# Kernel optimization log

Measured on AMD Instinct MI355X. Metric: run time of the kernel, lower is better.

The kernel has to match this reference:

```python
import functools
import jax, jax.numpy as jnp
from jax import lax
import numpy as np

D_MODEL = 1024
BATCH = 32
SEQ = 256
DEPTH = 2
DEC_BATCH = 2
DEC_SEQ = 1024
PAST_LEN = 256

GRID_W = 64
DH = 64
H_A = 8
KV_A = 2
H_B = 8
H_C = 8
H_D = 8
KV_D = 2
D_MIX_EVEN = (H_A + H_B) * DH
D_MIX_ODD = (H_C + H_D) * DH
D_FF = 2816
ADA_CHUNKS = 9
QBLOCK = 128
MLSTM_CHUNK = 64
NA_KH = 8
NA_KW = 16
NA_SLAB = 2 * NA_KW
SWA_WIN = 128
ROPE_THETA = 10000.0
ROPE_FREQS = DH // 4
ATTN_SCALE = DH ** -0.5
NEG_INF = -1e30
EPS = 1e-6
EVEN_SIZES = (H_A * DH, KV_A * DH, KV_A * DH, H_B * DH, H_B * DH, H_B * DH, 4 * H_B, H_B * DH)
ODD_SIZES = (H_C * DH, H_C * DH, H_C * DH, H_D * DH, KV_D * DH, KV_D * DH)


def rms_norm(x, g):
    xf = x.astype(jnp.float32)
    y = xf * lax.rsqrt(jnp.mean(xf * xf, axis=-1, keepdims=True) + EPS)
    return (y * g.astype(jnp.float32)).astype(x.dtype)


def modulate(h, shift, scale):
    return h * (1 + scale) + shift


def adaln(cond, w, b):
    m = jax.nn.silu(cond) @ w + b
    m = m.reshape(-1, 1, ADA_CHUNKS, D_MODEL)
    return [m[:, :, i] for i in range(ADA_CHUNKS)]


def swiglu(h, w_in, w_out):
    g, u = jnp.split(h @ w_in, 2, axis=-1)
    return (jax.nn.silu(g) * u) @ w_out


def split_cols(p, sizes):
    return jnp.split(p, np.cumsum(sizes)[:-1].tolist(), axis=-1)


def axial_rope(L, dtype):
    t = jnp.arange(L)
    pos = jnp.stack([t // GRID_W, t % GRID_W], axis=-1).astype(jnp.float32)
    freqs = ROPE_THETA ** (-jnp.arange(ROPE_FREQS, dtype=jnp.float32) / ROPE_FREQS)
    ang = (pos[:, :, None] * freqs).reshape(L, 2 * ROPE_FREQS)
    return jnp.cos(ang)[:, None, :].astype(dtype), jnp.sin(ang)[:, None, :].astype(dtype)


def apply_rope(x, cos, sin):
    x1, x2 = jnp.split(x, 2, axis=-1)
    return jnp.concatenate([x1 * cos - x2 * sin, x2 * cos + x1 * sin], axis=-1)


def attend_dense(q, k, v, sink=None):
    B, L, H, dh = q.shape
    KV = k.shape[2]
    G = H // KV
    nb = L // QBLOCK
    qb = q.reshape(B, nb, QBLOCK, KV, G, dh).swapaxes(0, 1)

    def block(qblk):
        s = jnp.einsum('bqkgd,bskd->bkgqs', qblk, k).astype(jnp.float32) * ATTN_SCALE
        if sink is None:
            p = jax.nn.softmax(s, axis=-1)
        else:
            sk = jnp.broadcast_to(sink.astype(jnp.float32).reshape(KV, G, 1, 1), s.shape[:-1] + (1,))
            p = jax.nn.softmax(jnp.concatenate([sk, s], axis=-1), axis=-1)[..., 1:]
        return jnp.einsum('bkgqs,bskd->bqkgd', p.astype(v.dtype), v)

    o = lax.map(block, qb)
    return o.swapaxes(0, 1).reshape(B, L, H * dh)


def swa_latent(q, k, v, k_ctx, v_ctx, sink):
    B, L, H, dh = q.shape
    KV = k.shape[2]
    G = H // KV
    nb = L // QBLOCK
    span = QBLOCK + 2 * SWA_WIN
    pad = ((0, 0), (SWA_WIN, SWA_WIN), (0, 0), (0, 0))
    kidx = jnp.arange(nb)[:, None] * QBLOCK + jnp.arange(span)[None, :]
    kb = jnp.pad(k, pad)[:, kidx]
    vb = jnp.pad(v, pad)[:, kidx]
    qb = q.reshape(B, nb, QBLOCK, KV, G, dh)
    s_loc = jnp.einsum('bnqkgd,bnskd->bnkgqs', qb, kb).astype(jnp.float32) * ATTN_SCALE
    qpos = jnp.arange(L).reshape(nb, QBLOCK)
    kpos = kidx - SWA_WIN
    ok = ((kpos[:, None, :] >= 0) & (kpos[:, None, :] < L)
          & (jnp.abs(kpos[:, None, :] - qpos[:, :, None]) <= SWA_WIN))
    s_loc = jnp.where(ok[None, :, None, None], s_loc, NEG_INF)
    s_ctx = jnp.einsum('bnqkgd,bskd->bnkgqs', qb, k_ctx).astype(jnp.float32) * ATTN_SCALE
    sk = jnp.broadcast_to(sink.astype(jnp.float32).reshape(1, 1, KV, G, 1, 1), s_ctx.shape[:-1] + (1,))
    p = jax.nn.softmax(jnp.concatenate([sk, s_ctx, s_loc], axis=-1), axis=-1).astype(v.dtype)
    P = k_ctx.shape[1]
    o = (jnp.einsum('bnkgqs,bskd->bnqkgd', p[..., 1:1 + P], v_ctx)
         + jnp.einsum('bnkgqs,bnskd->bnqkgd', p[..., 1 + P:], vb))
    return o.reshape(B, L, H * dh)


def na_latent(q, k, v, k_ctx, v_ctx, rpb):
    B, L, H, dh = q.shape
    rows = L // GRID_W
    kh = min(NA_KH, rows)
    ncb = GRID_W // NA_KW
    r = jnp.arange(rows)
    row_idx = jnp.clip(r - kh // 2, 0, rows - kh)[:, None] + jnp.arange(kh)[None, :]
    qcol = jnp.arange(GRID_W).reshape(ncb, NA_KW)
    col_idx = (jnp.clip(jnp.arange(ncb) * NA_KW - NA_KW // 2, 0, GRID_W - NA_SLAB)[:, None]
               + jnp.arange(NA_SLAB)[None, :])
    win_start = jnp.clip(qcol - NA_KW // 2, 0, GRID_W - NA_KW)
    col_ok = ((col_idx[:, None, :] >= win_start[..., None])
              & (col_idx[:, None, :] < win_start[..., None] + NA_KW))
    mask = jnp.broadcast_to(col_ok[:, :, None, :], (ncb, NA_KW, kh, NA_SLAB)).reshape(ncb, NA_KW, kh * NA_SLAB)
    gi = row_idx[:, None, :, None]
    gj = col_idx[None, :, None, :]
    kg = k.reshape(B, rows, GRID_W, H, dh)[:, gi, gj].reshape(B, rows, ncb, kh * NA_SLAB, H, dh)
    vg = v.reshape(B, rows, GRID_W, H, dh)[:, gi, gj].reshape(B, rows, ncb, kh * NA_SLAB, H, dh)
    qg = q.reshape(B, rows, ncb, NA_KW, H, dh)
    s_win = jnp.einsum('brnqhd,brnshd->brnhqs', qg, kg).astype(jnp.float32) * ATTN_SCALE
    dy = row_idx - r[:, None] + (NA_KH - 1)
    dx = jnp.clip(col_idx[:, None, :] - qcol[..., None] + (NA_KW - 1), 0, 2 * NA_KW - 2)
    bias = rpb.astype(jnp.float32)[:, dy[:, None, None, :, None], dx[None, :, :, None, :]]
    bias = bias.transpose(1, 2, 0, 3, 4, 5).reshape(rows, ncb, H, NA_KW, kh * NA_SLAB)
    s_win = jnp.where(mask[None, None, :, None], s_win + bias[None], NEG_INF)
    s_ctx = jnp.einsum('brnqhd,bshd->brnhqs', qg, k_ctx).astype(jnp.float32) * ATTN_SCALE
    p = jax.nn.softmax(jnp.concatenate([s_ctx, s_win], axis=-1), axis=-1).astype(v.dtype)
    P = k_ctx.shape[1]
    o = (jnp.einsum('brnhqs,bshd->brnqhd', p[..., :P], v_ctx)
         + jnp.einsum('brnhqs,brnshd->brnqhd', p[..., P:], vg))
    return o.reshape(B, L, H * dh)


def mlstm_scan(q, k, v, i_pre, f_pre, C0, n0, m0):
    B, L, H, dh = q.shape
    nc = L // MLSTM_CHUNK
    f32 = jnp.float32

    def chunks(a):
        return a.astype(f32).reshape((B, nc, MLSTM_CHUNK) + a.shape[2:]).swapaxes(0, 1)

    xs = (chunks(q), chunks(k) * (dh ** -0.5), chunks(v), chunks(i_pre),
          chunks(jax.nn.log_sigmoid(f_pre.astype(f32))))
    tri = jnp.tril(jnp.ones((MLSTM_CHUNK, MLSTM_CHUNK), dtype=bool))

    def step(carry, xc):
        C, n, m = carry
        qc, kc, vc, li, lf = xc
        li = li.swapaxes(1, 2)
        b = jnp.cumsum(lf.swapaxes(1, 2), axis=-1)
        d = jnp.where(tri, b[..., :, None] - b[..., None, :] + li[..., None, :], -jnp.inf)
        inter = b + m[..., None]
        mt = jnp.maximum(inter, d.max(axis=-1))
        w = jnp.exp(d - mt[..., None]) * jnp.einsum('bthd,bshd->bhts', qc, kc)
        w_inter = jnp.exp(inter - mt)
        num = (jnp.einsum('bhts,bshd->bhtd', w, vc)
               + w_inter[..., None] * jnp.einsum('bthk,bhkv->bhtv', qc, C))
        den = w.sum(axis=-1) + w_inter * jnp.einsum('bthk,bhk->bht', qc, n)
        h = num / jnp.maximum(jnp.abs(den), jnp.exp(-mt))[..., None]
        b_last = b[..., -1]
        dec = b_last[..., None] - b + li
        m_new = jnp.maximum(b_last + m, dec.max(axis=-1))
        ws = jnp.exp(dec - m_new[..., None])
        wc = jnp.exp(b_last + m - m_new)
        C_new = wc[..., None, None] * C + jnp.einsum('bhs,bshk,bshv->bhkv', ws, kc, vc)
        n_new = wc[..., None] * n + jnp.einsum('bhs,bshk->bhk', ws, kc)
        return (C_new, n_new, m_new), h.swapaxes(1, 2)

    (C, n, m), hs = lax.scan(step, (C0.astype(f32), n0.astype(f32), m0.astype(f32)), xs)
    return hs.swapaxes(0, 1).reshape(B, L, H, dh), C, n, m


def mlstm_bidir(qb, kb, vb, gates, ob, head_g, C0, n0, m0):
    B, L = qb.shape[:2]
    flip = lambda a: a[:, ::-1]
    hf, Cf, nf, mf = mlstm_scan(qb, kb, vb, gates[:, :, 0], gates[:, :, 1], C0[:, 0], n0[:, 0], m0[:, 0])
    hb, Cb, nb_, mb = mlstm_scan(flip(qb), flip(kb), flip(vb), flip(gates[:, :, 2]), flip(gates[:, :, 3]),
                                 C0[:, 1], n0[:, 1], m0[:, 1])
    h = (hf + flip(hb)).astype(qb.dtype)
    y = jax.nn.sigmoid(ob) * rms_norm(h, head_g.reshape(H_B, DH)).reshape(B, L, H_B * DH)
    return y, jnp.stack([Cf, Cb], axis=1), jnp.stack([nf, nb_], axis=1), jnp.stack([mf, mb], axis=1)


def even_project(h, w_in, qk_g, gate_b):
    B, L, _ = h.shape
    qa, ka, va, qb, kb, vb, gates, ob = split_cols(h @ w_in, EVEN_SIZES)
    qa = rms_norm(qa.reshape(B, L, H_A, DH), qk_g[0])
    ka = rms_norm(ka.reshape(B, L, KV_A, DH), qk_g[1])
    va = va.reshape(B, L, KV_A, DH)
    heads = lambda a: a.reshape(B, L, H_B, DH)
    gates = (gates + gate_b).reshape(B, L, 4, H_B)
    return qa, ka, va, heads(qb), heads(kb), heads(vb), gates, ob


def even_mixer_context(h, params):
    w_in, w_out, qk_g, gate_b, head_g = params
    B = h.shape[0]
    qa, ka, va, qb, kb, vb, gates, ob = even_project(h, w_in, qk_g, gate_b)
    ya = attend_dense(qa, ka, va)
    C0 = jnp.zeros((B, 2, H_B, DH, DH), jnp.float32)
    n0 = jnp.zeros((B, 2, H_B, DH), jnp.float32)
    m0 = jnp.zeros((B, 2, H_B), jnp.float32)
    yb, C, n, m = mlstm_bidir(qb, kb, vb, gates, ob, head_g, C0, n0, m0)
    return jnp.concatenate([ya, yb], axis=-1) @ w_out, (ka, va, C, n, m)


def even_mixer_latent(h, params, cache):
    w_in, w_out, qk_g, gate_b, head_g = params
    k_ctx, v_ctx, C0, n0, m0 = cache
    L = h.shape[1]
    qa, ka, va, qb, kb, vb, gates, ob = even_project(h, w_in, qk_g, gate_b)
    cos, sin = axial_rope(L, qa.dtype)
    qa, ka = apply_rope(qa, cos, sin), apply_rope(ka, cos, sin)
    ya = attend_dense(qa, jnp.concatenate([k_ctx.astype(ka.dtype), ka], axis=1),
                      jnp.concatenate([v_ctx.astype(va.dtype), va], axis=1))
    yb = mlstm_bidir(qb, kb, vb, gates, ob, head_g, C0, n0, m0)[0]
    return jnp.concatenate([ya, yb], axis=-1) @ w_out, ()

# ... rest of the reference not shown
```

## Files before the change

### kernel.hip

```cpp
#include <hip/hip_runtime.h>
#include <hip/hip_cooperative_groups.h>
#include <cstdio>
namespace cg = cooperative_groups;

#ifndef REP_MASK
#define REP_MASK 0
#endif
#ifndef SINGLE_LAUNCH
#define SINGLE_LAUNCH 1
#endif

typedef unsigned short u16;
typedef __attribute__((ext_vector_type(8))) short bf16x8;
typedef __attribute__((ext_vector_type(4))) float f32x4;
typedef __attribute__((ext_vector_type(4))) unsigned u32x4;
#define LAS __attribute__((address_space(3)))

constexpr int D = 1024, NCTX = 8192, MTOK = 10240;
constexpr int DFF = 2816, NFF = 5632;
constexpr int P0N = 2848, P0P = 3072, P1N = 2304;
constexpr int PSTR = 2944;
constexpr float EPS = 1e-6f;

enum { I_XP = 0, I_XS, I_C0K, I_C0V, I_SC, I_SN, I_SM, I_NAK, I_NAV, I_SWK, I_SWV, I_C, I_CCTX, I_NF,
// ... 169 lines not shown
  __syncthreads();
}

__device__ __forceinline__ int conv_units_of(int l, int kind) {
  return (kind == 0 || kind == 4) ? 1408 : ((kind == 1 || kind == 5) ? 704 : (kind == 3 ? 256 : (l ? 576 : 768)));
}
__device__ __forceinline__ void conv_job(CP p, int l, int kind, int tt, float* smh, int t, bool valid) {
  const float* mod = (const float*)(p->ws + OFF_MOD);
  float* bias = (float*)(p->ws + OFF_BIAS);
  const float* W; u16* Wt; int K, N, perm, ntn, which = -1;
  const int lb = l ? I_L1 : I_L0;
  if (kind == 0 || kind == 4) {
    const int f = kind == 4;
    W = p->in[lb + (f ? L_F2I : L_F1I)]; Wt = (u16*)(p->ws + OFF_WIN + (l * 2 + f) * SZ_WIN);
    K = 1024; N = NFF; perm = 1; ntn = 88; which = f ? 2 : 0;
  } else if (kind == 1 || kind == 5) {
    const int f = kind == 5;
    W = p->in[lb + (f ? L_F2O : L_F1O)]; Wt = (u16*)(p->ws + OFF_WOUT + (l * 2 + f) * SZ_WOUT);
    K = DFF; N = 1024; perm = 0; ntn = 16;
  } else if (kind == 2) {
    W = p->in[lb + L_MI]; Wt = (u16*)(p->ws + (l ? OFF_WMI1 : OFF_WMI0));
    K = 1024; N = l ? P1N : P0N; perm = 2; ntn = l ? 36 : 48; which = 1;
  } else {
    W = p->in[lb + L_MO]; Wt = (u16*)(p->ws + OFF_WMO + (size_t)l * D * D * 2);
    K = 1024; N = 1024; perm = 0; ntn = 16;
  }
  const int nt = tt % ntn, kt = tt / ntn;
  const bool wb = which >= 0;
  conv_tile(W, K, N, Wt, perm, kt, nt, smh, t, valid, wb ? mod + (l * 3) * 9216 + (3 * which) * 1024 : nullptr,
            wb ? bias + (size_t)((l * 3 + which) * 3) * NFF : nullptr);
}

__device__ __forceinline__ void conv_side_job(CP p, int side, int nwg, float* sm) {
  const int tid = get_tid(), half = tid >> 8, t = tid & 255;
  float* smh = sm + half * 8192;
  const int first = ((int)gridDim.x >= nwg + 32) ? nwg : 0;
  const int nb = (int)gridDim.x - first;
  if ((int)blockIdx.x < first) return;
  const int U = (side == 1) ? 3136 : 5056;
  for (int ub = ((int)blockIdx.x - first) * 2; ub < U; ub += nb * 2) {
    int u = ub + half;
    const bool valid = u < U;
    if (!valid) u = 0;
    int l, kind, tt;
    if (side == 1) {
      l = 0;
      if (u < 768) { kind = 2; tt = u; } else if (u < 1024) { kind = 3; tt = u - 768; }
      else if (u < 2432) { kind = 4; tt = u - 1024; } else { kind = 5; tt = u - 2432; }
    } else {
      l = 1;
      if (u < 1408) { kind = 0; tt = u; } else if (u < 2112) { kind = 1; tt = u - 1408; }
      else if (u < 2688) { kind = 2; tt = u - 2112; } else if (u < 2944) { kind = 3; tt = u - 2688; }
      else if (u < 4352) { kind = 4; tt = u - 2944; } else { kind = 5; tt = u - 4352; }
    }
    conv_job(p, l, kind, tt, smh, t, valid);
  }
}

__device__ __forceinline__ void prep_a_phase(CP p, float* sm) {
  const int tid = get_tid(), half = tid >> 8, t = tid & 255;
  float* smh = sm + half * 8192;
  constexpr int U_CONV = 704, U_ADA = 288, U_ROPE = 64;
  for (int ub = blockIdx.x * 2; ub < U_ADA; ub += gridDim.x * 2) {
    int u = ub + half;
    adaln_unit(p, u, smh, t, u < U_ADA);
  }
  for (int ub = blockIdx.x * 2; ub < U_CONV; ub += gridDim.x * 2) {
    int u = ub + half;
    bool valid = u < U_CONV;
    if (!valid) u = 0;
    conv_job(p, 0, 1, u, smh, t, valid);
  }
  for (int u = blockIdx.x; u < U_ROPE; u += gridDim.x) {
    int e = u * 512 + tid;
    int tk = e >> 5, i = e & 31;
    float pos = (i < 16) ? (float)(tk >> 6) : (float)(tk & 63);
    float fr = powf(10000.f, -(float)(i & 15) / 16.f);
    float ang = pos * fr;
    float* rc = (float*)(p->ws + OFF_ROPE);
    rc[e] = cosf(ang);
    rc[32768 + e] = sinf(ang);
  }
}

__device__ __forceinline__ void prep_b_phase(CP p, float* sm, const int dry) {
  const int tid = get_tid(), half = tid >> 8, t = tid & 255, lane = tid & 63, w = tid >> 6;
  float* smh = sm + half * 8192;
  const float* mod = (const float*)(p->ws + OFF_MOD);
  constexpr int U_CONV = 1408;
  for (int ub = blockIdx.x * 2; ub < U_CONV; ub += gridDim.x * 2) {
    int u = ub + half;
    bool valid = u < U_CONV;
    if (!valid) u = 0;
    conv_job(p, 0, 0, u, smh, t, valid);
  }
  {
    float* x = p->out + O_X;
    u16* xn = (u16*)(p->ws + OFF_XN);
    float* rowss = (float*)(p->ws + OFF_ROWSS);
    const float4* g = (const float4*)(p->in[I_L0 + L_NORM]);
    for (int row = blockIdx.x * 8 + w; row < MTOK; row += gridDim.x * 8) {
      const float4* src = (row < NCTX) ? (const float4*)(p->in[I_XP] + (size_t)row * D) : (const float4*)(p->in[I_XS] + (size_t)(row - NCTX) * D);
      float4* xr = (float4*)(x + (size_t)row * D);
      const float4* sc = (const float4*)(mod + (size_t)cond_of(row) * 9216 + 1024);
      float ss = 0.f;
#pragma unroll
      for (int i = 0; i < 4; ++i) {
        int q = lane + i * 64;
        float4 v = src[q];
        ss += v.x * v.x + v.y * v.y + v.z * v.z + v.w * v.w;
        xr[q] = v;
        float4 gg = g[q], s2 = sc[q];
        uint2 o = make_uint2(pack2(v.x * (gg.x * (1.f + s2.x)), v.y * (gg.y * (1.f + s2.y))), pack2(v.z * (gg.z * (1.f + s2.z)), v.w * (gg.w * (1.f + s2.w))));
        *(uint2*)(xn + (size_t)row * D + q * 4) = o;
      }
      ss = wave_sum(ss);
      if (lane == 0) rowss[row] = ss;
    }
  }
}

__device__ __forceinline__ void final_phase(CP p) {
  const int tid = get_tid(), lane = tid & 63, w = tid >> 6;
  float* x = p->out + O_X;
  const float* rowss = (const float*)(p->ws + OFF_ROWSS) + 6 * MTOK;
  const float4* g = (const float4*)p->in[I_NF];
  for (int row = blockIdx.x * 8 + w; row < MTOK; row += gridDim.x * 8) {
    float4* xr = (float4*)(x + (size_t)row * D);
    const float rstd = rsqrtf(rowss[row] * (1.f / 1024.f) + EPS);
#pragma unroll
    for (int i = 0; i < 4; ++i) {
      int q = lane + i * 64;
      float4 v = xr[q], gg = g[q];
      xr[q] = make_float4(v.x * rstd * gg.x, v.y * rstd * gg.y, v.z * rstd * gg.z, v.w * rstd * gg.w);
    }
  }
}

enum { EPI_SWIGLU = 0, EPI_RESID = 1, EPI_MIX0 = 2, EPI_MIX1 = 3 };
constexpr int BM = 256, BK = 64, HALF = 128, HT = HALF * BK, NXCD = 8, WGM = 8;

__device__ __forceinline__ int lds_byte(int r, int c) {
  int st = (r >> 4) * 2 + (c >> 5), rr = r & 15, cc = c & 31, ob = rr * 64 + cc * 2;
  return st * 1024 + (ob ^ (((ob >> 9) & 1) << 5));
}
__device__ __forceinline__ void stage_rc(int b, int& R, int& C) {
  int st = b / 1024, sb = b % 1024, swz = sb ^ (((sb >> 9) & 1) << 5);
  R = (st >> 1) * 16 + swz / 64; C = (st & 1) * 32 + (swz % 64) / 2;
}

template <int EPI>
__device__ __forceinline__ void gemm256_tile(CP p, const u16* A, const u16* Bt, const int K,
                                             const int brow, const int bcol, int l, int gchunk, float coef, int nid, u16* shm, const int tid) {
#define SAI(b, h) ((b) * 2 + (h))
#define SBI(b, h) (4 + (b) * 2 + (h))
#define STAGE(PI, BASE, br, kt) do { \
    const char* _gb = (const char*)(BASE) + ((long)(br) * K + (long)(kt) * BK) * 2; \
    char* _lp = (char*)shm + (PI) * (HT * 2) + wave_lds; \
    __builtin_amdgcn_global_load_lds((const unsigned*)(_gb + voff0), (LAS unsigned*)(_lp), 16, 0, 0); \
    __builtin_amdgcn_global_load_lds((const unsigned*)(_gb + (long)K * 128 + voff0), (LAS unsigned*)(_lp + 8192), 16, 0, 0); } while (0)
#define LDA(dst, PI) do { unsigned _o = sw_ + a_uni; asm volatile("" : "+v"(_o)); _o &= 0x23F0u; \
    _Pragma("unroll") for (int m = 0; m < 4; ++m) _Pragma("unroll") for (int k = 0; k < 2; ++k) \
      dst[m][k] = *reinterpret_cast<const bf16x8*>((const char*)shm + (PI) * (HT * 2) + m * 2048 + k * 1024 + _o); } while (0)
#define LDB(dst, PI) do { unsigned _o = sw_ + b_uni; asm volatile("" : "+v"(_o)); _o &= 0x33F0u; \
    _Pragma("unroll") for (int n = 0; n < 2; ++n) _Pragma("unroll") for (int k = 0; k < 2; ++k) \
      dst[n][k] = *reinterpret_cast<const bf16x8*>((const char*)shm + (PI) * (HT * 2) + n * 2048 + k * 1024 + _o); } while (0)
#define MMA(ai, bj, At_, Bt_) do { __builtin_amdgcn_s_setprio(1); \
    _Pragma("unroll") for (int m = 0; m < 4; ++m) _Pragma("unroll") for (int n = 0; n < 2; ++n) _Pragma("unroll") for (int k = 0; k < 2; ++k) \
      acc[ai][bj][m][n] = __builtin_amdgcn_mfma_f32_16x16x32_bf16(At_[m][k], Bt_[n][k], acc[ai][bj][m][n], 0, 0, 0); \
    __builtin_amdgcn_s_setprio(0); } while (0)
#define WAIT_V(n) asm volatile("s_waitcnt vmcnt(" #n ")" ::: "memory")
#define WAIT_L(n) asm volatile("s_waitcnt lgkmcnt(" #n ")" ::: "memory")
#define BAR __builtin_amdgcn_s_barrier()
#define SCHED __builtin_amdgcn_sched_barrier(0)
  const int wid = __builtin_amdgcn_readfirstlane(tid >> 6), lane = tid & 63, wr = wid >> 2, wc = wid & 3, fr = lane & 15, fq = lane >> 4;
  const int wave_lds = (wid & 7) * 1024;
  unsigned voff0;
  { int r_, c_; stage_rc(tid * 16, r_, c_); voff0 = (unsigned)(r_ * K + c_) * 2u; }
  const unsigned sw_ = (unsigned)((fr * 64 + fq * 16) ^ ((((fr * 64 + fq * 16) >> 9) & 1) << 5));
  const unsigned a_uni = (unsigned)(wr * 8192), b_uni = (unsigned)(wc * 4096);
  f32x4 acc[2][2][4][2];
#pragma unroll
  for (int a = 0; a < 2; ++a)
#pragma unroll
    for (int b = 0; b < 2; ++b)
#pragma unroll
      for (int m = 0; m < 4; ++m)
#pragma unroll
        for (int n = 0; n < 2; ++n) acc[a][b][m][n] = (f32x4){0.f, 0.f, 0.f, 0.f};
  bf16x8 At[4][2], B0[2][2], B1[2][2];
  const int nt = K / BK;
  WAIT_V(0);
  __syncthreads();
  STAGE(SBI(0, 0), Bt, bcol, 0); STAGE(SAI(0, 0), A, brow, 0);
  STAGE(SBI(0, 1), Bt, bcol + HALF, 0); STAGE(SAI(0, 1), A, brow + HALF, 0);
  if (wr == 1) BAR;
  WAIT_V(4); BAR;
  STAGE(SBI(1, 0), Bt, bcol, 1); STAGE(SAI(1, 0), A, brow, 1); STAGE(SBI(1, 1), Bt, bcol + HALF, 1);
  WAIT_V(6); BAR;
  for (int t = 0; t < nt - 2; t += 2) {
    LDB(B0, SBI(0, 0)); SCHED; LDA(At, SAI(0, 0)); STAGE(SAI(1, 1), A, brow + HALF, t + 1);
    WAIT_L(8); BAR; WAIT_L(0); MMA(0, 0, At, B0); BAR; SCHED;
    LDB(B1, SBI(0, 1)); STAGE(SBI(0, 0), Bt, bcol, t + 2);
    BAR; WAIT_L(0); MMA(0, 1, At, B1); BAR;
    LDA(At, SAI(0, 1)); STAGE(SAI(0, 0), A, brow, t + 2);
    BAR; WAIT_L(0); MMA(1, 0, At, B0); BAR; SCHED;
    STAGE(SBI(0, 1), Bt, bcol + HALF, t + 2);
    WAIT_V(6); BAR; MMA(1, 1, At, B1); BAR;
    LDB(B0, SBI(1, 0)); SCHED; LDA(At, SAI(1, 0)); STAGE(SAI(0, 1), A, brow + HALF, t + 2);
    WAIT_L(8); BAR; WAIT_L(0); MMA(0, 0, At, B0); BAR; SCHED;
    LDB(B1, SBI(1, 1)); STAGE(SBI(1, 0), Bt, bcol, t + 3);
    BAR; WAIT_L(0); MMA(0, 1, At, B1); BAR;
    LDA(At, SAI(1, 1)); STAGE(SAI(1, 0), A, brow, t + 3);
    BAR; WAIT_L(0); MMA(1, 0, At, B0); BAR; SCHED;
    STAGE(SBI(1, 1), Bt, bcol + HALF, t + 3);
    WAIT_V(6); BAR; MMA(1, 1, At, B1); BAR;
  }
  { LDB(B0, SBI(0, 0)); LDA(At, SAI(0, 0)); STAGE(SAI(1, 1), A, brow + HALF, nt - 1);
    BAR; WAIT_L(0); MMA(0, 0, At, B0); BAR;
    LDB(B1, SBI(0, 1)); BAR; WAIT_L(0); MMA(0, 1, At, B1); BAR;
    LDA(At, SAI(0, 1)); WAIT_V(4); BAR; WAIT_L(0); MMA(1, 0, At, B0); MMA(1, 1, At, B1); BAR; }
  { LDB(B0, SBI(1, 0)); LDA(At, SAI(1, 0)); WAIT_V(2); BAR; WAIT_L(0); MMA(0, 0, At, B0); BAR;
    LDB(B1, SBI(1, 1)); WAIT_V(0); BAR; WAIT_L(0); MMA(0, 1, At, B1); BAR;
    LDA(At, SAI(1, 1)); BAR; WAIT_L(0); MMA(1, 0, At, B0); MMA(1, 1, At, B1); BAR; }
  if (wr == 0) BAR;
#undef SAI
#undef SBI
#undef STAGE
#undef LDA
#undef LDB
#undef MMA
#undef WAIT_V
#undef WAIT_L
#undef BAR
#undef SCHED
  if (EPI == EPI_SWIGLU) {
    u16* H = (u16*)(p->ws + OFF_HP);
    const int hc0 = (bcol >> 1) + wc * 32 + fr;
    const float* rowss = (const float*)(p->ws + OFF_ROWSS) + (size_t)nid * MTOK;
    const float* bias = (const float*)(p->ws + OFF_BIAS) + (size_t)(nid * 3 + cond_of(brow)) * NFF;
    float bg[2], bu[2];
#pragma unroll
    for (int n = 0; n < 2; ++n) { bg[n] = bias[hc0 + n * 16]; bu[n] = bias[DFF + hc0 + n * 16]; }
#pragma unroll
    for (int ai = 0; ai < 2; ++ai)
#pragma unroll
      for (int m = 0; m < 4; ++m)
#pragma unroll
        for (int j = 0; j < 4; ++j) {
          int row = brow + ai * 128 + wr * 64 + m * 16 + fq * 4 + j;
          const float rstd = rsqrtf(rowss[row] * (1.f / 1024.f) + EPS);
#pragma unroll
          for (int n = 0; n < 2; ++n) {
            float g = acc[ai][0][m][n][j] * rstd + bg[n], u = acc[ai][1][m][n][j] * rstd + bu[n];
            float h = g / (1.f + __expf(-g)) * u;
            H[(size_t)row * DFF + hc0 + n * 16] = f2bf(h);
          }
        }
  } else if (EPI == EPI_RESID) {
    float* x = p->out + O_X;
    const float* mod = (const float*)(p->ws + OFF_MOD);
    u16* xn = (u16*)(p->ws + OFF_XN);
    float* rowss = (float*)(p->ws + OFF_ROWSS) + (size_t)nid * MTOK;
    const int cnd = cond_of(brow);
    const float* gp = mod + (l * 3 + cnd) * 9216 + gchunk * 1024;
    const bool has_next = nid < 6;
    const int ln = (nid % 6) / 3, wn = nid % 3;
    const float* ngp = p->in[(ln ? I_L1 : I_L0) + L_NORM] + wn * 1024;
    const float* scp = mod + (ln * 3 + cnd) * 9216 + (3 * wn + 1) * 1024;
    float gt[2][2], gs[2][2];
#pragma unroll
    for (int bj = 0; bj < 2; ++bj)
#pragma unroll
      for (int n = 0; n < 2; ++n) {
        int col = bcol + bj * 128 + wc * 32 + n * 16 + fr;
        gt[bj][n] = coef * gp[col];
        gs[bj][n] = has_next ? ngp[col] * (1.f + scp[col]) : 0.f;
      }
#pragma unroll
    for (int ai = 0; ai < 2; ++ai)
#pragma unroll
      for (int m = 0; m < 4; ++m)
#pragma unroll
        for (int j = 0; j < 4; ++j) {
          int row = brow + ai * 128 + wr * 64 + m * 16 + fq * 4 + j;
          float ss = 0.f;
#pragma unroll
          for (int bj = 0; bj < 2; ++bj)
#pragma unroll
            for (int n = 0; n < 2; ++n) {
              int col = bcol + bj * 128 + wc * 32 + n * 16 + fr;
              size_t idx = (size_t)row * D + col;
              float xv = x[idx] + gt[bj][n] * acc[ai][bj][m][n][j];
              x[idx] = xv;
              ss += xv * xv;
              if (has_next) xn[idx] = f2bf(xv * gs[bj][n]);
            }
          ss = grp16_sum(ss);
          if (fr == 0 && nid < 7) unsafeAtomicAdd(rowss + row, ss);
        }
  } else {
    u16* proj = (u16*)(p->ws + OFF_HP);
    const bool isctx = brow < NCTX;
    const int c0 = bcol + wc * 64;
    const float* rc = (const float*)(p->ws + OFF_ROPE);
    const float* rowss = (const float*)(p->ws + OFF_ROWSS) + (size_t)nid * MTOK;
    const float* bias = (const float*)(p->ws + OFF_BIAS) + (size_t)(nid * 3 + cond_of(brow)) * NFF;
    float bz[2][2];
#pragma unroll
    for (int bj = 0; bj < 2; ++bj)
#pragma unroll
      for (int n = 0; n < 2; ++n) { int col = c0 + bj * 32 + n * 16 + fr; bz[bj][n] = (col < ((EPI == EPI_MIX0) ? P0N : P1N)) ? bias[col] : 0.f; }
    bool do_norm = false, do_rope = false;
    const float* ng = nullptr;
    float* o32 = nullptr; int ostr = 0;
    bool elementwise = false;
    if (EPI == EPI_MIX0) {
      if (c0 < 512) { do_norm = true; ng = p->in[I_L0 + L_X0]; do_rope = !isctx; }
      else if (c0 < 640) { do_norm = true; ng = p->in[I_L0 + L_X0] + 64; do_rope = !isctx; if (isctx) { o32 = p->out + O_K0 + (c0 - 512); ostr = 128; } }
      else if (c0 < 768) { if (isctx) { o32 = p->out + O_V0 + (c0 - 640); ostr = 128; } }
      else if (c0 >= 2304) elementwise = true;
    } else {
      if (c0 < 512) {}
      else if (c0 < 1024) { if (isctx) { o32 = p->out + O_KC1 + (c0 - 512); ostr = 512; } }
      else if (c0 < 1536) { if (isctx) { o32 = p->out + O_VC1 + (c0 - 1024); ostr = 512; } }
      else if (c0 < 2048) { do_rope = !isctx; }
      else if (c0 < 2176) { do_rope = !isctx; if (isctx) { o32 = p->out + O_KD1 + (c0 - 2048); ostr = 128; } }
      else { if (isctx) { o32 = p->out + O_VD1 + (c0 - 2176); ostr = 128; } }
    }
    if (elementwise) {
      float* gates = (float*)(p->ws + OFF_GATES);
      const float* gb = p->in[I_L0 + L_X1];
#pragma unroll
      for (int ai = 0; ai < 2; ++ai)
#pragma unroll
        for (int m = 0; m < 4; ++m)
#pragma unroll
          for (int j = 0; j < 4; ++j) {
            int row = brow + ai * 128 + wr * 64 + m * 16 + fq * 4 + j;
            const float rstd = rsqrtf(rowss[row] * (1.f / 1024.f) + EPS);
#pragma unroll
            for (int bj = 0; bj < 2; ++bj)
#pragma unroll
              for (int n = 0; n < 2; ++n) {
                int col = c0 + bj * 32 + n * 16 + fr;
                float v = acc[ai][bj][m][n][j] * rstd + bz[bj][n];
                if (col < 2336) gates[(size_t)row * 32 + (col - 2304)] = v + gb[col - 2304];
                else if (col < P0N) proj[(size_t)row * PSTR + col] = f2bf(v);
              }
          }
    } else {
#pragma unroll
      for (int ai = 0; ai < 2; ++ai)
#pragma unroll
        for (int m = 0; m < 4; ++m)
#pragma unroll
          for (int j = 0; j < 4; ++j) {
            int row = brow + ai * 128 + wr * 64 + m * 16 + fq * 4 + j;
            const float rstd0 = rsqrtf(rowss[row] * (1.f / 1024.f) + EPS);
            float v0 = acc[ai][0][m][0][j] * rstd0 + bz[0][0], v1 = acc[ai][0][m][1][j] * rstd0 + bz[0][1];
            float v2 = acc[ai][1][m][0][j] * rstd0 + bz[1][0], v3 = acc[ai][1][m][1][j] * rstd0 + bz[1][1];
            if (do_norm) {
              float ss = v0 * v0 + v1 * v1 + v2 * v2 + v3 * v3;
              ss = grp16_sum(ss);
              float rstd = rsqrtf(ss * (1.f / 64.f) + EPS);
              v0 = v0 * rstd * ng[fr]; v1 = v1 * rstd * ng[16 + fr]; v2 = v2 * rstd * ng[32 + fr]; v3 = v3 * rstd * ng[48 + fr];
            }
            if (do_rope) {
              int tk = (row - NCTX) & 1023;
              float ca = rc[tk * 32 + fr], sa = rc[32768 + tk * 32 + fr];
              float cb = rc[tk * 32 + 16 + fr], sb = rc[32768 + tk * 32 + 16 + fr];
              float a0 = v0 * ca - v2 * sa, a2 = v2 * ca + v0 * sa;
              float a1 = v1 * cb - v3 * sb, a3 = v3 * cb + v1 * sb;
              v0 = a0; v1 = a1; v2 = a2; v3 = a3;
            }
            u16* pr = proj + (size_t)row * PSTR + c0 + fr;
            pr[0] = f2bf(v0); pr[16] = f2bf(v1); pr[32] = f2bf(v2); pr[48] = f2bf(v3);
            if (o32) {
              float* o = o32 + (size_t)row * ostr + fr;
              o[0] = v0; o[16] = v1; o[32] = v2; o[48] = v3;
            }
          }
    }
  }
}

template <int EPI>
__device__ __forceinline__ void gemm_phase(CP p, const u16* A, const u16* Bt, int K, int nN, int l, int gchunk, float coef, int nid, u16* smem, int side = 0) {
  const int tid = get_tid();
  const int nM = MTOK / BM, nwg = nM * nN;
  for (int t = blockIdx.x; t < nwg; t += gridDim.x) {
    int wgid = t;
    { int q = nwg / NXCD, r = nwg % NXCD, xcd = wgid % NXCD, off = wgid / NXCD;
      wgid = (xcd < r ? xcd * (q + 1) : r * (q + 1) + (xcd - r) * q) + off; }
    int nig = WGM * nN, gid = wgid / nig, fm = gid * WGM, gsz = min(nM - fm, WGM);
    int pm = fm + ((wgid % nig) % gsz), pn = (wgid % nig) / gsz;
    gemm256_tile<EPI>(p, A, Bt, K, pm * BM, pn * BM, l, gchunk, coef, nid, smem, tid);
  }
  if (EPI == EPI_RESID && side) { __syncthreads(); conv_side_job(p, side, nwg, (float*)smem); }
}

__device__ __forceinline__ void load_tile_bf16(float* dst, const u16* src, long rstride, float scale, int tid) {
  int r = tid >> 2, part = tid & 3;
  const uint4* s = (const uint4*)(src + (long)r * rstride + part * 16);
  uint4 a = s[0], b = s[1];
  float4* d = (float4*)(dst + r * TS + part * 16);
  d[0] = make_float4(bflo(a.x) * scale, bfhi(a.x) * scale, bflo(a.y) * scale, bfhi(a.y) * scale);
  d[1] = make_float4(bflo(a.z) * scale, bfhi(a.z) * scale, bflo(a.w) * scale, bfhi(a.w) * scale);
  d[2] = make_float4(bflo(b.x) * scale, bfhi(b.x) * scale, bflo(b.y) * scale, bfhi(b.y) * scale);
  d[3] = make_float4(bflo(b.z) * scale, bfhi(b.z) * scale, bflo(b.w) * scale, bfhi(b.w) * scale);
}
__device__ __forceinline__ void tile_ld_regs(const u16* src, long rstride, int tid, uint4& a, uint4& b) {
  int r = tid >> 2, part = tid & 3;
  const uint4* s = (const uint4*)(src + (long)r * rstride + part * 16);
  a = s[0]; b = s[1];
}
__device__ __forceinline__ void tile_st_regs(float* dst, int tid, const uint4& a, const uint4& b, float scale) {
  int r = tid >> 2, part = tid & 3;
  float4* d = (float4*)(dst + r * TS + part * 16);
  d[0] = make_float4(bflo(a.x) * scale, bfhi(a.x) * scale, bflo(a.y) * scale, bfhi(a.y) * scale);
  d[1] = make_float4(bflo(a.z) * scale, bfhi(a.z) * scale, bflo(a.w) * scale, bfhi(a.w) * scale);
  d[2] = make_float4(bflo(b.x) * scale, bfhi(b.x) * scale, bflo(b.y) * scale, bfhi(b.y) * scale);
  d[3] = make_float4(bflo(b.z) * scale, bfhi(b.z) * scale, bflo(b.w) * scale, bfhi(b.w) * scale);
}
__device__ __forceinline__ void load_tile_f32(float* dst, const float* src, long rstride, int tid) {
  int r = tid >> 2, part = tid & 3;
  const float4* s = (const float4*)(src + (long)r * rstride + part * 16);
  float4* d = (float4*)(dst + r * TS + part * 16);
  d[0] = s[0]; d[1] = s[1]; d[2] = s[2]; d[3] = s[3];
}
typedef __attribute__((ext_vector_type(2))) float f32x2;
__device__ __forceinline__ void qk_micro(const float* Qs, const float* Ks, int ty, int tx, float s[4][4]) {
  f32x2 s2[4][4];
#pragma unroll
  for (int i = 0; i < 4; ++i)
#pragma unroll
    for (int j = 0; j < 4; ++j) s2[i][j] = (f32x2){0.f, 0.f};
#pragma unroll 2
  for (int d4 = 0; d4 < 16; ++d4) {
    f32x4 q[4], k[4];
#pragma unroll
    for (int i = 0; i < 4; ++i) q[i] = *(const f32x4*)(Qs + (ty * 4 + i) * TS + d4 * 4);
#pragma unroll
    for (int j = 0; j < 4; ++j) k[j] = *(const f32x4*)(Ks + (tx + 16 * j) * TS + d4 * 4);
#pragma unroll
    for (int i = 0; i < 4; ++i)
#pragma unroll
      for (int j = 0; j < 4; ++j) {
        s2[i][j] += q[i].xy * k[j].xy;
        s2[i][j] += q[i].zw * k[j].zw;
      }
  }
#pragma unroll
  for (int i = 0; i < 4; ++i)
#pragma unroll
    for (int j = 0; j < 4; ++j) s[i][j] = s2[i][j].x + s2[i][j].y;
}
__device__ __forceinline__ void pv_micro(const float* Ps, const float* Vs, int ty, int tx, float o[4][4]) {
  f32x2 oa[4], ob[4];
#pragma unroll
  for (int i = 0; i < 4; ++i) { oa[i] = (f32x2){o[i][0], o[i][1]}; ob[i] = (f32x2){o[i][2], o[i][3]}; }
#pragma unroll 2
  for (int s4 = 0; s4 < 16; ++s4) {
    f32x4 pp[4], v[4];
#pragma unroll
    for (int i = 0; i < 4; ++i) pp[i] = *(const f32x4*)(Ps + (ty * 4 + i) * TS + s4 * 4);
#pragma unroll
    for (int q = 0; q < 4; ++q) v[q] = *(const f32x4*)(Vs + (s4 * 4 + q) * TS + tx * 4);
#pragma unroll
    for (int i = 0; i < 4; ++i)
#pragma unroll
      for (int q = 0; q < 4; ++q) {
        const float ps = pp[i][q];
        const f32x2 p2 = (f32x2){ps, ps};
        oa[i] += p2 * v[q].xy;
        ob[i] += p2 * v[q].zw;
      }
  }
#pragma unroll
  for (int i = 0; i < 4; ++i) { o[i][0] = oa[i].x; o[i][1] = oa[i].y; o[i][2] = ob[i].x; o[i][3] = ob[i].y; }
}

struct AttnDesc {
  int qrow0, qcol, ocol;
  const float* ck; const float* cv; int cstride; int nctx;
  int krow0, nloc, kcol, vcol;
  int mode;
  int a0;
  int r0;
  const float* rpb;
  float sink; int has_sink;
};

constexpr int AS_ = 72;
__device__ __forceinline__ void attn_item(CP p, const AttnDesc& d, float* sm) {
  const int tid = get_tid(), w = tid >> 6, lane = tid & 63, fr = lane & 15, fq = lane >> 4, half = w >> 2;
  const u16* proj = (const u16*)(p->ws + OFF_HP);
  u16* Ks = (u16*)sm;
  u16* Vt = Ks + 64 * AS_;
  u16* Ps = Vt + 64 * AS_ + w * (16 * AS_);
  bf16x8 qf[2];
  {
    const u16* qp = proj + (size_t)(d.qrow0 + w * 16 + fr) * PSTR + d.qcol + fq * 8;
    qf[0] = *(const bf16x8*)(qp);
    qf[1] = *(const bf16x8*)(qp + 32);
  }
  float m_i[4], l_i[4];
  f32x4 o[4];
#pragma unroll
  for (int j = 0; j < 4; ++j) {
    m_i[j] = d.has_sink ? d.sink : -1e30f;
    l_i[j] = (d.has_sink && fr == 0) ? 1.f : 0.f;
  }
#pragma unroll
  for (int n = 0; n < 4; ++n) o[n] = (f32x4){0.f, 0.f, 0.f, 0.f};
  const int ntiles = d.nctx + d.nloc;
  const int lrow = tid >> 3, lc8 = tid & 7;
  float4 kf0, kf1, vf0, vf1;
  u32x4 kq, vq;
  auto issue = [&](int tile) {
    if (tile < d.nctx) {
      const size_t off = (size_t)(tile * 64 + lrow) * d.cstride + lc8 * 8;
      kf0 = *(const float4*)(d.ck + off); kf1 = *(const float4*)(d.ck + off + 4);
      vf0 = *(const float4*)(d.cv + off); vf1 = *(const float4*)(d.cv + off + 4);
    } else {
      const u16* base = proj + (size_t)(d.krow0 + (tile - d.nctx) * 64 + lrow) * PSTR + lc8 * 8;
      kq = *(const u32x4*)(base + d.kcol);
      vq = *(const u32x4*)(base + d.vcol);
    }
  };
  issue(0);
  for (int tile = 0; tile < ntiles; ++tile) {
    __syncthreads();
    if (tile < d.nctx) {
      kq = (u32x4){pack2(kf0.x, kf0.y), pack2(kf0.z, kf0.w), pack2(kf1.x, kf1.y), pack2(kf1.z, kf1.w)};
// ... 575 lines not shown
```

Measured before the change: 1.769 ms.

## Stage GEMM epilogues through LDS for coalesced vector global stores

The SwiGLU, residual and projection epilogues of the fused GEMM now write their results into shared memory first, then copy them out with wide 16-byte row-contiguous stores. This replaces scattered 2-byte and 4-byte per-lane writes. The residual epilogue is reorganised so each wave reads and writes whole float4 rows of x and xn and reduces row sums with a wave reduction. The per-lane swizzle offset is now recomputed from mbcnt instead of being held in a register, which may relieve register pressure. The change adds extra barriers and LDS round-trips, and reuses the GEMM staging buffer, whose capacity has to cover the larger tiles.

```diff
diff --git a/kernel.hip b/kernel.hip
--- a/kernel.hip
+++ b/kernel.hip
@@ -345,6 +345,8 @@
 template <int EPI>
 __device__ __forceinline__ void gemm256_tile(CP p, const u16* A, const u16* Bt, const int K,
                                              const int brow, const int bcol, int l, int gchunk, float coef, int nid, u16* shm, const int tid) {
+#define SWZ_LANE() ([]() { unsigned ln = __builtin_amdgcn_mbcnt_hi(~0u, __builtin_amdgcn_mbcnt_lo(~0u, 0u)); asm volatile("" : "+v"(ln)); \
+    unsigned ob = (ln & 15u) * 64u + (ln >> 4) * 16u; return ob ^ (((ob >> 9) & 1u) << 5); }())
 #define SAI(b, h) ((b) * 2 + (h))
 #define SBI(b, h) (4 + (b) * 2 + (h))
 #define STAGE(PI, BASE, br, kt) do { \
@@ -352,10 +354,10 @@
     char* _lp = (char*)shm + (PI) * (HT * 2) + wave_lds; \
     __builtin_amdgcn_global_load_lds((const unsigned*)(_gb + voff0), (LAS unsigned*)(_lp), 16, 0, 0); \
     __builtin_amdgcn_global_load_lds((const unsigned*)(_gb + (long)K * 128 + voff0), (LAS unsigned*)(_lp + 8192), 16, 0, 0); } while (0)
-#define LDA(dst, PI) do { unsigned _o = sw_ + a_uni; asm volatile("" : "+v"(_o)); _o &= 0x23F0u; \
+#define LDA(dst, PI) do { unsigned _o = SWZ_LANE() + a_uni; asm volatile("" : "+v"(_o)); _o &= 0x23F0u; \
     _Pragma("unroll") for (int m = 0; m < 4; ++m) _Pragma("unroll") for (int k = 0; k < 2; ++k) \
       dst[m][k] = *reinterpret_cast<const bf16x8*>((const char*)shm + (PI) * (HT * 2) + m * 2048 + k * 1024 + _o); } while (0)
-#define LDB(dst, PI) do { unsigned _o = sw_ + b_uni; asm volatile("" : "+v"(_o)); _o &= 0x33F0u; \
+#define LDB(dst, PI) do { unsigned _o = SWZ_LANE() + b_uni; asm volatile("" : "+v"(_o)); _o &= 0x33F0u; \
     _Pragma("unroll") for (int n = 0; n < 2; ++n) _Pragma("unroll") for (int k = 0; k < 2; ++k) \
       dst[n][k] = *reinterpret_cast<const bf16x8*>((const char*)shm + (PI) * (HT * 2) + n * 2048 + k * 1024 + _o); } while (0)
 #define MMA(ai, bj, At_, Bt_) do { __builtin_amdgcn_s_setprio(1); \
@@ -370,7 +372,6 @@
   const int wave_lds = (wid & 7) * 1024;
   unsigned voff0;
   { int r_, c_; stage_rc(tid * 16, r_, c_); voff0 = (unsigned)(r_ * K + c_) * 2u; }
-  const unsigned sw_ = (unsigned)((fr * 64 + fq * 16) ^ ((((fr * 64 + fq * 16) >> 9) & 1) << 5));
   const unsigned a_uni = (unsigned)(wr * 8192), b_uni = (unsigned)(wc * 4096);
   f32x4 acc[2][2][4][2];
 #pragma unroll
@@ -418,6 +419,7 @@
     LDA(At, SAI(1, 1)); BAR; WAIT_L(0); MMA(1, 0, At, B0); MMA(1, 1, At, B1); BAR; }
   if (wr == 0) BAR;
 #undef SAI
+#undef SWZ_LANE
 #undef SBI
 #undef STAGE
 #undef LDA
@@ -429,71 +431,101 @@
 #undef SCHED
   if (EPI == EPI_SWIGLU) {
     u16* H = (u16*)(p->ws + OFF_HP);
-    const int hc0 = (bcol >> 1) + wc * 32 + fr;
+    const int hcl = wc * 32 + fr;
+    const int hc0 = (bcol >> 1) + hcl;
     const float* rowss = (const float*)(p->ws + OFF_ROWSS) + (size_t)nid * MTOK;
     const float* bias = (const float*)(p->ws + OFF_BIAS) + (size_t)(nid * 3 + cond_of(brow)) * NFF;
     float bg[2], bu[2];
 #pragma unroll
     for (int n = 0; n < 2; ++n) { bg[n] = bias[hc0 + n * 16]; bu[n] = bias[DFF + hc0 + n * 16]; }
+    u16* Hs = shm;
 #pragma unroll
     for (int ai = 0; ai < 2; ++ai)
 #pragma unroll
       for (int m = 0; m < 4; ++m)
 #pragma unroll
         for (int j = 0; j < 4; ++j) {
-          int row = brow + ai * 128 + wr * 64 + m * 16 + fq * 4 + j;
-          const float rstd = rsqrtf(rowss[row] * (1.f / 1024.f) + EPS);
+          const int rl = ai * 128 + wr * 64 + m * 16 + fq * 4 + j;
+          const float rstd = rsqrtf(rowss[brow + rl] * (1.f / 1024.f) + EPS);
 #pragma unroll
           for (int n = 0; n < 2; ++n) {
             float g = acc[ai][0][m][n][j] * rstd + bg[n], u = acc[ai][1][m][n][j] * rstd + bu[n];
             float h = g / (1.f + __expf(-g)) * u;
-            H[(size_t)row * DFF + hc0 + n * 16] = f2bf(h);
+            Hs[rl * 136 + hcl + n * 16] = f2bf(h);
           }
         }
+    __syncthreads();
+#pragma unroll
+    for (int i = 0; i < 8; ++i) {
+      const int q = tid + 512 * i, r = q >> 4, c = q & 15;
+      const u32x4 v = *(const u32x4*)(Hs + r * 136 + c * 8);
+      *(u32x4*)(H + (size_t)(brow + r) * DFF + (bcol >> 1) + c * 8) = v;
+    }
   } else if (EPI == EPI_RESID) {
     float* x = p->out + O_X;
     const float* mod = (const float*)(p->ws + OFF_MOD);
     u16* xn = (u16*)(p->ws + OFF_XN);
     float* rowss = (float*)(p->ws + OFF_ROWSS) + (size_t)nid * MTOK;
     const int cnd = cond_of(brow);
-    const float* gp = mod + (l * 3 + cnd) * 9216 + gchunk * 1024;
     const bool has_next = nid < 6;
     const int ln = (nid % 6) / 3, wn = nid % 3;
-    const float* ngp = p->in[(ln ? I_L1 : I_L0) + L_NORM] + wn * 1024;
-    const float* scp = mod + (ln * 3 + cnd) * 9216 + (3 * wn + 1) * 1024;
-    float gt[2][2], gs[2][2];
+    const int col4 = bcol + lane * 4;
+    float4 gt4 = *(const float4*)(mod + (l * 3 + cnd) * 9216 + gchunk * 1024 + col4);
+    gt4.x *= coef; gt4.y *= coef; gt4.z *= coef; gt4.w *= coef;
+    float4 gs4 = make_float4(0.f, 0.f, 0.f, 0.f);
+    if (has_next) {
+      const float4 ng = *(const float4*)(p->in[(ln ? I_L1 : I_L0) + L_NORM] + wn * 1024 + col4);
+      const float4 sc = *(const float4*)(mod + (ln * 3 + cnd) * 9216 + (3 * wn + 1) * 1024 + col4);
+      gs4 = make_float4(ng.x * (1.f + sc.x), ng.y * (1.f + sc.y), ng.z * (1.f + sc.z), ng.w * (1.f + sc.w));
+    }
+    float* Cs = (float*)shm;
+    float4 xv0[16], xv1[16];
+#pragma unroll
+    for (int i = 0; i < 16; ++i) xv0[i] = *(const float4*)(x + (size_t)(brow + wid + 8 * i) * D + col4);
 #pragma unroll
     for (int bj = 0; bj < 2; ++bj)
 #pragma unroll
-      for (int n = 0; n < 2; ++n) {
-        int col = bcol + bj * 128 + wc * 32 + n * 16 + fr;
-        gt[bj][n] = coef * gp[col];
-        gs[bj][n] = has_next ? ngp[col] * (1.f + scp[col]) : 0.f;
+      for (int m = 0; m < 4; ++m)
+#pragma unroll
+        for (int n = 0; n < 2; ++n)
+#pragma unroll
+          for (int j = 0; j < 4; ++j)
+            Cs[(wr * 64 + m * 16 + fq * 4 + j) * 260 + bj * 128 + wc * 32 + n * 16 + fr] = acc[0][bj][m][n][j];
+    __syncthreads();
+#pragma unroll
+    for (int ai = 0; ai < 2; ++ai) {
+      if (ai) {
+#pragma unroll
+        for (int i = 0; i < 16; ++i) xv1[i] = *(const float4*)(x + (size_t)(brow + 128 + wid + 8 * i) * D + col4);
+        __syncthreads();
+#pragma unroll
+        for (int bj = 0; bj < 2; ++bj)
+#pragma unroll
+          for (int m = 0; m < 4; ++m)
+#pragma unroll
+            for (int n = 0; n < 2; ++n)
+#pragma unroll
+              for (int j = 0; j < 4; ++j)
+                Cs[(wr * 64 + m * 16 + fq * 4 + j) * 260 + bj * 128 + wc * 32 + n * 16 + fr] = acc[1][bj][m][n][j];
+        __syncthreads();
       }
 #pragma unroll
-    for (int ai = 0; ai < 2; ++ai)
-#pragma unroll
-      for (int m = 0; m < 4; ++m)
-#pragma unroll
-        for (int j = 0; j < 4; ++j) {
-          int row = brow + ai * 128 + wr * 64 + m * 16 + fq * 4 + j;
-          float ss = 0.f;
-#pragma unroll
-          for (int bj = 0; bj < 2; ++bj)
-#pragma unroll
-            for (int n = 0; n < 2; ++n) {
-              int col = bcol + bj * 128 + wc * 32 + n * 16 + fr;
-              size_t idx = (size_t)row * D + col;
-              float xv = x[idx] + gt[bj][n] * acc[ai][bj][m][n][j];
-              x[idx] = xv;
-              ss += xv * xv;
-              if (has_next) xn[idx] = f2bf(xv * gs[bj][n]);
-            }
-          ss = grp16_sum(ss);
-          if (fr == 0 && nid < 7) unsafeAtomicAdd(rowss + row, ss);
-        }
+      for (int i = 0; i < 16; ++i) {
+        const int r = wid + 8 * i;
+        const int row = brow + ai * 128 + r;
+        const float4 a = *(const float4*)(Cs + r * 260 + lane * 4);
+        float4 xv = ai ? xv1[i] : xv0[i];
+        xv.x += gt4.x * a.x; xv.y += gt4.y * a.y; xv.z += gt4.z * a.z; xv.w += gt4.w * a.w;
+        *(float4*)(x + (size_t)row * D + col4) = xv;
+        float ss = xv.x * xv.x + xv.y * xv.y + xv.z * xv.z + xv.w * xv.w;
+        if (has_next) *(uint2*)(xn + (size_t)row * D + col4) = make_uint2(pack2(xv.x * gs4.x, xv.y * gs4.y), pack2(xv.z * gs4.z, xv.w * gs4.w));
+        ss = wave_sum(ss);
+        if (lane == 0 && nid < 7) unsafeAtomicAdd(rowss + row, ss);
+      }
+    }
   } else {
     u16* proj = (u16*)(p->ws + OFF_HP);
+    u16* Pst = shm;
     const bool isctx = brow < NCTX;
     const int c0 = bcol + wc * 64;
     const float* rc = (const float*)(p->ws + OFF_ROPE);
@@ -539,7 +571,7 @@
                 int col = c0 + bj * 32 + n * 16 + fr;
                 float v = acc[ai][bj][m][n][j] * rstd + bz[bj][n];
                 if (col < 2336) gates[(size_t)row * 32 + (col - 2304)] = v + gb[col - 2304];
-                else if (col < P0N) proj[(size_t)row * PSTR + col] = f2bf(v);
+                else if (col < P0N) Pst[(row - brow) * 264 + (col - bcol)] = f2bf(v);
               }
           }
     } else {
@@ -567,13 +599,20 @@
               float a1 = v1 * cb - v3 * sb, a3 = v3 * cb + v1 * sb;
               v0 = a0; v1 = a1; v2 = a2; v3 = a3;
             }
-            u16* pr = proj + (size_t)row * PSTR + c0 + fr;
+            u16* pr = Pst + (row - brow) * 264 + (c0 - bcol) + fr;
             pr[0] = f2bf(v0); pr[16] = f2bf(v1); pr[32] = f2bf(v2); pr[48] = f2bf(v3);
             if (o32) {
               float* o = o32 + (size_t)row * ostr + fr;
               o[0] = v0; o[16] = v1; o[32] = v2; o[48] = v3;
             }
           }
+    }
+    __syncthreads();
+#pragma unroll 1
+    for (int i = 0; i < 16; ++i) {
+      const int q = tid + 512 * i, r = q >> 5, c = q & 31;
+      const int col = bcol + c * 8;
+      if (col < PSTR) *(u32x4*)(proj + (size_t)(brow + r) * PSTR + col) = *(const u32x4*)(Pst + r * 264 + c * 8);
     }
   }
 }
```

After: 1.684 ms. 4.8% less time.
